# Performance work log

Hardware: AMD Instinct MI355X
Metric: run time of the kernel (lower is better)

The kernel has to match this reference:

```python
import math
import jax
import jax.numpy as jnp
from jax import lax

D_MODEL = 1024
BATCH = 2
SEQ = 8192
DEPTH = 2

GRID_W = 64
CTX_LEN = 256
EPS = 1e-6
F32 = jnp.float32

F_GROUPS = 4
F_GROUP_DIM = D_MODEL // 16
F_WIDTH = F_GROUPS * F_GROUP_DIM
DA_HEADS = 4
DA_QK_DIM = D_MODEL // 16
DA_V_DIM = 2 * DA_QK_DIM
DA_QK_WIDTH = DA_HEADS * 2 * DA_QK_DIM
DA_WIDTH = DA_HEADS * DA_V_DIM
ATT_SCALE = DA_QK_DIM ** -0.5
QBLOCK = 128
ROPE_BASE = 10000.0
CV_WIDTH = D_MODEL // 4
CONV_TAPS = 31
POOL_WINDOWS = (2, 4, 8, 16)
P_GROUP_DIM = D_MODEL // 16
P_WIDTH = len(POOL_WINDOWS) * P_GROUP_DIM
N_BRANCH = 4
D_FF = ((8 * D_MODEL // 3 + 127) // 128) * 128
FFN_TAPS = 3

OFF_F = 0
OFF_Q = OFF_F + F_WIDTH
OFF_K = OFF_Q + DA_QK_WIDTH
OFF_V = OFF_K + DA_QK_WIDTH
OFF_C = OFF_V + DA_WIDTH
OFF_P = OFF_C + 2 * CV_WIDTH
OFF_G = OFF_P + P_WIDTH
IN_WIDTH = OFF_G + N_BRANCH * D_MODEL


def rmsnorm(x, g):
    xf = x.astype(F32)
    y = xf * lax.rsqrt(jnp.mean(xf * xf, axis=-1, keepdims=True) + EPS)
    return (y * g.astype(F32)).astype(x.dtype)


def layernorm(x, g, b):
    xf = x.astype(F32)
    mu = jnp.mean(xf, axis=-1, keepdims=True)
    var = jnp.mean(jnp.square(xf - mu), axis=-1, keepdims=True)
    return ((xf - mu) * lax.rsqrt(var + EPS) * g.astype(F32) + b.astype(F32)).astype(x.dtype)


def dwconv(x, w, b):
    taps = w.shape[0]
    pad = (taps - 1) // 2
    y = lax.conv_general_dilated(x, w[:, None, :].astype(x.dtype), (1,), [(pad, taps - 1 - pad)],
                                 dimension_numbers=('NWC', 'WIO', 'NWC'),
                                 feature_group_count=x.shape[-1])
    return y + b


def axial_tables(rows, dtype):
    nf = DA_QK_DIM // 4
    inv = ROPE_BASE ** (-jnp.arange(nf, dtype=F32) / nf)
    r = jnp.repeat(jnp.arange(rows, dtype=F32), GRID_W)
    col = jnp.tile(jnp.arange(GRID_W, dtype=F32), rows)
    ar = r[:, None] * inv
    ac = col[:, None] * inv
    sh = (rows * GRID_W, 1, 1, nf)
    return (jnp.cos(ar).reshape(sh).astype(dtype), jnp.sin(ar).reshape(sh).astype(dtype),
            jnp.cos(ac).reshape(sh).astype(dtype), jnp.sin(ac).reshape(sh).astype(dtype))


def rot_half(x, cos, sin):
    m = x.shape[-1] // 2
    x1, x2 = x[..., :m], x[..., m:]
    return jnp.concatenate([x1 * cos - x2 * sin, x2 * cos + x1 * sin], axis=-1)


def axial_rope(x, rope):
    cos_r, sin_r, cos_c, sin_c = rope
    n = x.shape[-1] // 2
    return jnp.concatenate([rot_half(x[..., :n], cos_r, sin_r), rot_half(x[..., n:], cos_c, sin_c)], axis=-1)


def diff_attention(q, k, v, lam):
    b, lq = q.shape[0], q.shape[1]
    nb = lq // QBLOCK
    qb = (q * ATT_SCALE).reshape(b, nb, QBLOCK, DA_HEADS, 2, DA_QK_DIM).swapaxes(0, 1)

    def block(qi):
        s = jnp.einsum('bqhmd,bkhmd->bhmqk', qi, k).astype(F32)
        pr = jax.nn.softmax(s, axis=-1)
        w = pr[:, :, 0] - lam * pr[:, :, 1]
        return jnp.einsum('bhqk,bkhd->bqhd', w.astype(v.dtype), v)

    o = lax.map(block, qb)
    return o.swapaxes(0, 1).reshape(b, lq, DA_HEADS, DA_V_DIM)


def fourier_mix(u):
    b, l, _ = u.shape
    ug = u.astype(F32).reshape(b, l, F_GROUPS, F_GROUP_DIM)
    y = jnp.real(jnp.fft.fft2(ug, axes=(1, 3), norm='ortho'))
    return y.reshape(b, l, F_WIDTH).astype(u.dtype)


def conformer_conv(u, dw_w, dw_b, ln_g, ln_b):
    a, gt = jnp.split(u, 2, axis=-1)
    z = a * jax.nn.sigmoid(gt)
    z = dwconv(z, dw_w, dw_b)
    z = layernorm(z, ln_g, ln_b)
    return jax.nn.silu(z)


def multiscale_pool(u, pool_w, pool_scale):
    b, l, _ = u.shape
    uf = u.astype(F32)
    csum = jnp.concatenate([jnp.zeros((b, 1, P_WIDTH), F32), jnp.cumsum(uf, axis=1)], axis=1)
    t = jnp.arange(l)
    means = []
    for g, win in enumerate(POOL_WINDOWS):
        lo = jnp.clip(t - win // 2, 0, l - 1)
        hi = jnp.clip(t + win - win // 2 - 1, 0, l - 1)
        cs = csum[..., g * P_GROUP_DIM:(g + 1) * P_GROUP_DIM]
        cnt = (hi - lo + 1).astype(F32)[None, :, None]
        means.append((cs[:, hi + 1] - cs[:, lo]) / cnt)
    d = (jnp.concatenate(means, axis=-1) - uf).astype(u.dtype)
    d = d.reshape(b, l, len(POOL_WINDOWS), P_GROUP_DIM)
    y = jnp.einsum('blgc,gcd->blgd', d, pool_w).reshape(b, l, P_WIDTH)
    return y * pool_scale


def token_mixer(p, k_ctx, v_ctx, rope, lam, lam_init, subln_g, conv_dw_w, conv_dw_b, conv_ln_g, conv_ln_b,
                pool_w, pool_scale, wo_f, wo_a, wo_c, wo_p, w_out):
    b, l, _ = p.shape
    u_f = p[..., OFF_F:OFF_Q]
    q = p[..., OFF_Q:OFF_K].reshape(b, l, DA_HEADS, 2, DA_QK_DIM)
    k = p[..., OFF_K:OFF_V].reshape(b, l, DA_HEADS, 2, DA_QK_DIM)
    v = p[..., OFF_V:OFF_C].reshape(b, l, DA_HEADS, DA_V_DIM)
    u_c = p[..., OFF_C:OFF_P]
    u_p = p[..., OFF_P:OFF_G]
    gates = jax.nn.sigmoid(p[..., OFF_G:].astype(F32)).astype(p.dtype).reshape(b, l, N_BRANCH, D_MODEL)
    if rope is None:
        keys, vals = k, v
    else:
        q = axial_rope(q, rope)
        keys = jnp.concatenate([k_ctx, axial_rope(k, rope)], axis=1)
        vals = jnp.concatenate([v_ctx, v], axis=1)
    o_a = diff_attention(q, keys, vals, lam)
    o_a = (rmsnorm(o_a, subln_g) * (1.0 - lam_init)).reshape(b, l, DA_WIDTH)
    y = (gates[:, :, 0] * (fourier_mix(u_f) @ wo_f)
         + gates[:, :, 1] * (o_a @ wo_a)
         + gates[:, :, 2] * (conformer_conv(u_c, conv_dw_w, conv_dw_b, conv_ln_g, conv_ln_b) @ wo_c)
         + gates[:, :, 3] * (multiscale_pool(u_p, pool_w, pool_scale) @ wo_p))
    return y @ w_out


def conv_ffn(h, w_up, dw_w, dw_b, w_down):
    val, gt = jnp.split(h @ w_up, 2, axis=-1)
    gt = jax.nn.gelu(dwconv(gt, dw_w, dw_b), approximate=False)
    return (val * gt) @ w_down


def setup_inputs(seed: int = 0) -> dict:
    key = jax.random.key(seed)
    ks = jax.random.split(key, 30)

    def nrm(i, shape, s):
        return jax.random.normal(ks[i], shape, F32) * s

    L, D = DEPTH, D_MODEL
    return {
        "x": nrm(0, (BATCH, SEQ, D), 1.0),
        "c": nrm(1, (BATCH, D), 1.0),
        "ctx": nrm(2, (BATCH, CTX_LEN, D), 1.0),
        "c_ctx": nrm(3, (D,), 1.0),
        "norm1_g": 1.0 + nrm(4, (L, D), 0.02),
        "norm2_g": 1.0 + nrm(5, (L, D), 0.02),
        "ada_w": nrm(6, (L, D, 6 * D), 0.5 * D ** -0.5),
        "ada_b": nrm(7, (L, 6 * D), 0.02),
        "w_in": nrm(8, (L, D, IN_WIDTH), D ** -0.5),
        "lam_q1": nrm(9, (L, DA_QK_DIM), 0.1),
        "lam_k1": nrm(10, (L, DA_QK_DIM), 0.1),
        "lam_q2": nrm(11, (L, DA_QK_DIM), 0.1),
        "lam_k2": nrm(12, (L, DA_QK_DIM), 0.1),
        "subln_g": 1.0 + nrm(13, (L, DA_V_DIM), 0.02),
        "conv_dw_w": nrm(14, (L, CONV_TAPS, CV_WIDTH), CONV_TAPS ** -0.5),
        "conv_dw_b": nrm(15, (L, CV_WIDTH), 0.02),
        "conv_ln_g": 1.0 + nrm(16, (L, CV_WIDTH), 0.02),
        "conv_ln_b": nrm(17, (L, CV_WIDTH), 0.02),
        "pool_w": nrm(18, (L, len(POOL_WINDOWS), P_GROUP_DIM, P_GROUP_DIM), P_GROUP_DIM ** -0.5),
        "pool_scale": 1.0 + nrm(19, (L, P_WIDTH), 0.02),
        "wo_f": nrm(20, (L, F_WIDTH, D), F_WIDTH ** -0.5),
        "wo_a": nrm(21, (L, DA_WIDTH, D), DA_WIDTH ** -0.5),
        "wo_c": nrm(22, (L, CV_WIDTH, D), CV_WIDTH ** -0.5),
        "wo_p": nrm(23, (L, P_WIDTH, D), P_WIDTH ** -0.5),
        "w_out": nrm(24, (L, D, D), D ** -0.5),
        "w_up": nrm(25, (L, D, 2 * D_FF), D ** -0.5),
        "ffn_dw_w": nrm(26, (L, FFN_TAPS, D_FF), FFN_TAPS ** -0.5),
        "ffn_dw_b": nrm(27, (L, D_FF), 0.02),
        "w_down": nrm(28, (L, D_FF, D), D_FF ** -0.5),
        "final_g": 1.0 + nrm(29, (D,), 0.02),
    }


def reference(x, c, ctx, c_ctx, norm1_g, norm2_g, ada_w, ada_b, w_in, lam_q1, lam_k1, lam_q2, lam_k2,
              subln_g, conv_dw_w, conv_dw_b, conv_ln_g, conv_ln_b, pool_w, pool_scale, wo_f, wo_a, wo_c,
              wo_p, w_out, w_up, ffn_dw_w, ffn_dw_b, w_down, final_g):
    b = x.shape[0]
    n_ctx = ctx.shape[1]
    rows = x.shape[1] // GRID_W
    rope = axial_tables(rows, x.dtype)
    for l in range(DEPTH):
        last = l == DEPTH - 1
        lam_init = 0.8 - 0.6 * math.exp(-0.3 * l)
        lam = (jnp.exp(jnp.sum(lam_q1[l].astype(F32) * lam_k1[l].astype(F32)))
               - jnp.exp(jnp.sum(lam_q2[l].astype(F32) * lam_k2[l].astype(F32))) + lam_init)
        mod_x = (jax.nn.silu(c) @ ada_w[l] + ada_b[l])[:, None, :]
        mod_c = (jax.nn.silu(c_ctx) @ ada_w[l] + ada_b[l])[None, None, :]
        sh1, sc1, g1, sh2, sc2, g2 = jnp.split(mod_x, 6, axis=-1)
        csh1, csc1, cg1, csh2, csc2, cg2 = jnp.split(mod_c, 6, axis=-1)

        hc = rmsnorm(ctx, norm1_g[l]) * (1.0 + csc1) + csh1
        if last:
            kv_c = hc @ w_in[l][:, OFF_K:OFF_C]
        else:
            pc = hc @ w_in[l]
            kv_c = pc[..., OFF_K:OFF_C]
        k_c = kv_c[..., :DA_QK_WIDTH].reshape(b, n_ctx, DA_HEADS, 2, DA_QK_DIM)
        v_c = kv_c[..., DA_QK_WIDTH:].reshape(b, n_ctx, DA_HEADS, DA_V_DIM)

        hx = rmsnorm(x, norm1_g[l]) * (1.0 + sc1) + sh1
        x = x + g1 * token_mixer(hx @ w_in[l], k_c, v_c, rope, lam, lam_init, subln_g[l], conv_dw_w[l],
                                 conv_dw_b[l], conv_ln_g[l], conv_ln_b[l], pool_w[l], pool_scale[l],
                                 wo_f[l], wo_a[l], wo_c[l], wo_p[l], w_out[l])
        hx2 = rmsnorm(x, norm2_g[l]) * (1.0 + sc2) + sh2
        x = x + g2 * conv_ffn(hx2, w_up[l], ffn_dw_w[l], ffn_dw_b[l], w_down[l])

        if not last:
            ctx = ctx + cg1 * token_mixer(pc, None, None, None, lam, lam_init, subln_g[l], conv_dw_w[l],
                                          conv_dw_b[l], conv_ln_g[l], conv_ln_b[l], pool_w[l], pool_scale[l],
                                          wo_f[l], wo_a[l], wo_c[l], wo_p[l], w_out[l])
            hc2 = rmsnorm(ctx, norm2_g[l]) * (1.0 + csc2) + csh2
            ctx = ctx + cg2 * conv_ffn(hc2, w_up[l], ffn_dw_w[l], ffn_dw_b[l], w_down[l])
    return rmsnorm(x, final_g)
```

## Files before the change

### kernel.hip

```cpp
#include <hip/hip_runtime.h>
#include <cstdio>
#include <cstdint>

#define LAS __attribute__((address_space(3)))
#define GAS __attribute__((address_space(1)))
typedef unsigned short bf16_t;
typedef short bf16x8 __attribute__((ext_vector_type(8)));
typedef short s16x4 __attribute__((ext_vector_type(4)));
typedef float f32x2 __attribute__((ext_vector_type(2)));
typedef float f32x4 __attribute__((ext_vector_type(4)));
typedef float f32x16 __attribute__((ext_vector_type(16)));
typedef unsigned u32x2 __attribute__((ext_vector_type(2)));
typedef unsigned u32x4 __attribute__((ext_vector_type(4)));

#ifndef ATT_V
#define ATT_V 2
#endif
#ifndef MK_N_LAUNCHES
#define MK_N_LAUNCHES 1
#endif

constexpr int DM = 1024, SEQ = 8192, NBATCH = 2, CTXL = 256;
constexpr int ML = NBATCH * SEQ;
constexpr int MC = NBATCH * CTXL;
// ... 647 lines not shown

__device__ __forceinline__ int vkey(int g) { const int s_ = g >> 5, kk = ((s_ >> 2) << 3) | ((g >> 2) & 7); return (kk & ~0xC) | ((kk & 4) << 1) | ((kk & 8) >> 1); }
template <int VAR>
__device__ __forceinline__ void attn_unit(const bf16_t* __restrict__ Qb, const bf16_t* __restrict__ Kh, const bf16_t* __restrict__ Vh, int nkeys,
                                          bf16_t* __restrict__ Ob, float lam, float osc, const float* __restrict__ sg, char* lds, const int tid) {
  const int wid = __builtin_amdgcn_readfirstlane(tid >> 6), lane = tid & 63, r32 = lane & 31, hi = lane >> 5;
  const int comp = wid >> 2, qw = wid & 3, kcol = comp * 128;
  const lds_ptr L3 = (lds_ptr)(unsigned)(uintptr_t)lds;
  float* ws = (float*)(lds + 3 * SHM_K + 3 * SHM_V) + wid * 64; float* li_l = ws; float* al_l = ws + 32;
  float mhat = 0.f, l_reg = 0.f; f32x16 o[4] = {}; bf16x8 qr[4]; f32x16 negm = {};
  const bf16_t* Qw = Qb + (long)(qw * QBLK + r32) * LDQ + comp * 64 + hi * 8;
#pragma unroll
  for (int d0 = 0; d0 < 4; ++d0) qr[d0] = *reinterpret_cast<const bf16x8*>(Qw + d0 * 16);
  const int sr = tid >> 4, sc = (tid & 15) * 8;
  const int kr0 = 4 * wid + (lane >> 4), kr1 = kr0 + 32;
  const bf16_t* ksrc0 = Kh + (long)kr0 * LDQ + (((lane & 15) ^ (kr0 & 7)) << 3); const bf16_t* ksrc1 = Kh + (long)kr1 * LDQ + (((lane & 15) ^ (kr1 & 7)) << 3);
  const int g0_ = 64 * wid + lane, g1_ = g0_ + 512;
  const int vk0 = vkey(g0_), vk1 = vkey(g1_);
  const bf16_t* vsrc0 = Vh + (long)vk0 * LDQ + ((g0_ >> 5) & 3) * 32 + (g0_ & 3) * 8; const bf16_t* vsrc1 = Vh + (long)vk1 * LDQ + ((g1_ >> 5) & 3) * 32 + (g1_ & 3) * 8;
  const unsigned kd0 = (unsigned)(uintptr_t)lds + wid * 1024, kd1 = kd0 + 8192, vd0 = (unsigned)(uintptr_t)lds + 3 * SHM_K + wid * 1024, vd1 = vd0 + 8192;
  lds_cptr kq[4];
#pragma unroll
  for (int d0 = 0; d0 < 4; ++d0) kq[d0] = L3 + r32 * 256 + ((kcol + d0 * 32 + hi * 16) ^ ((r32 & 7) << 4));
  const lds_cptr vp0 = L3 + 3 * SHM_K + v_rd_base(lane);
#define GLDS(src, dst) __builtin_amdgcn_global_load_lds((const unsigned*)(src), (__attribute__((address_space(3))) unsigned*)(dst), 16, 0, 0)
#define DMAK(t, slot) do { if constexpr (!(VAR & 8)) { GLDS(ksrc0 + (long)(t) * KVBLK * LDQ, (unsigned)__builtin_amdgcn_readfirstlane(kd0 + (slot) * SHM_K)); GLDS(ksrc1 + (long)(t) * KVBLK * LDQ, (unsigned)__builtin_amdgcn_readfirstlane(kd1 + (slot) * SHM_K)); } } while (0)
#define DMAV(t, off) do { if constexpr (!(VAR & 8)) { GLDS(vsrc0 + (long)(t) * KVBLK * LDQ, (unsigned)__builtin_amdgcn_readfirstlane(vd0 + (off))); GLDS(vsrc1 + (long)(t) * KVBLK * LDQ, (unsigned)__builtin_amdgcn_readfirstlane(vd1 + (off))); } } while (0)
#ifndef ATT_PRIO
#define ATT_PRIO 1
#endif
#define PRIO(x) do { if (ATT_PRIO == 1) __builtin_amdgcn_s_setprio(x); } while (0)
#define PRIO1(x) do { if (ATT_PRIO == 2) __builtin_amdgcn_s_setprio(x); } while (0)
#define VMW() asm volatile("s_waitcnt vmcnt(0)" ::: "memory")
#define BARW(n) do { asm volatile("s_waitcnt vmcnt(" #n ") lgkmcnt(0)" ::: "memory"); __builtin_amdgcn_s_barrier(); asm volatile("" ::: "memory"); } while (0)
  f32x16 pA0, pA1, pB0, pB1; u32x4 pw0 = {}, pw1 = {}, pw2 = {}, pw3 = {}; const int NT = nkeys / KVBLK; bool resc = false;
#define KF(KOFF, d0, half) ldk(kq[d0] + (KOFF) + 8192 * (half))
#define PKA(P, B, A0, A1) do { if constexpr (!(VAR & 1)) { A0 = cvt2bf(P[B + 0], P[B + 1]); A1 = cvt2bf(P[B + 2], P[B + 3]); sacc += P[B + 0]; sacc += P[B + 1]; sacc += P[B + 2]; sacc += P[B + 3]; } } while (0)
#define PKB(P, B, A0, A1, PW) do { if constexpr (!(VAR & 1)) { const unsigned b0_ = cvt2bf(P[B + 4], P[B + 5]), b1_ = cvt2bf(P[B + 6], P[B + 7]); \
    auto r0_ = __builtin_amdgcn_permlane32_swap(A0, b0_, false, false); auto r1_ = __builtin_amdgcn_permlane32_swap(A1, b1_, false, false); \
    PW = (u32x4){r0_[0], r1_[0], r0_[1], r1_[1]}; sacc += P[B + 4]; sacc += P[B + 5]; sacc += P[B + 6]; sacc += P[B + 7]; } } while (0)
#define H1(C0, C1, P0, P1, KOFF, FIN) do { \
    float sacc = 0.f; unsigned a0_ = 0, a1_ = 0; \
    bf16x8 f0 = KF(KOFF, 0, 0), f1 = KF(KOFF, 0, 1), f2 = KF(KOFF, 1, 0); SBAR(); \
    MF(C0, f0, qr[0], negm); { f0 = KF(KOFF, 1, 1); if (FIN) PKA(P0, 0, a0_, a1_); } SBAR(); \
    MF(C1, f1, qr[0], negm); { f1 = KF(KOFF, 2, 0); if (FIN) PKB(P0, 0, a0_, a1_, pw0); } SBAR(); \
    MF(C0, f2, qr[1], C0);   { f2 = KF(KOFF, 2, 1); if (FIN) PKA(P0, 8, a0_, a1_); } SBAR(); \
    MF(C1, f0, qr[1], C1);   { f0 = KF(KOFF, 3, 0); if (FIN) PKB(P0, 8, a0_, a1_, pw1); } SBAR(); \
    MF(C0, f1, qr[2], C0);   { f1 = KF(KOFF, 3, 1); if (FIN) PKA(P1, 0, a0_, a1_); } SBAR(); \
    MF(C1, f2, qr[2], C1);   { if (FIN) PKB(P1, 0, a0_, a1_, pw2); } SBAR(); \
    MF(C0, f0, qr[3], C0);   { if (FIN) PKA(P1, 8, a0_, a1_); } SBAR(); \
    MF(C1, f1, qr[3], C1);   { if (FIN) PKB(P1, 8, a0_, a1_, pw3); } SBAR(); \
    if (FIN) { auto rr_ = __builtin_amdgcn_permlane32_swap(__float_as_uint(sacc), __float_as_uint(sacc), false, false); l_reg += __uint_as_float(rr_[0]) + __uint_as_float(rr_[1]); } \
  } while (0)
#define VRD(VOFF, ks, d0, LO, HI) do { LO = vtr(vp0 + (VOFF) + v_rd_off(d0, ks, 0)); HI = vtr(vp0 + (VOFF) + v_rd_off(d0, ks, 1)); } while (0)
#define PAF(k) __builtin_bit_cast(bf16x8, pw##k)
#define MX3(a, b, c) ((VAR & 2) ? (a) : fmaxf(fmaxf((a), (b)), (c)))
#define EX(X, i) do { if constexpr (!(VAR & 2)) X[i] = __builtin_amdgcn_exp2f(X[i]); } while (0)
#define PIN2(X, Y) asm volatile("" : "+v"(X), "+v"(Y))
#define H2(C0, C1, VOFF, DOPV, FIRST) do { \
    s16x4 l0, h0, l1, h1, l2, h2; float ma, mb, rm; \
    if (DOPV) { VRD(VOFF, 0, 0, l0, h0); VRD(VOFF, 0, 1, l1, h1); VRD(VOFF, 0, 2, l2, h2); } SBAR(); \
    if (DOPV) { MF(o[0], PAF(0), VF(l0, h0), o[0]); VRD(VOFF, 0, 3, l0, h0); } ma = MX3(C0[0], C0[1], C1[0]); mb = MX3(C0[2], C0[3], C1[1]); ma = MX3(ma, C1[2], C1[3]); mb = MX3(mb, C0[4], C0[5]); SBAR(); \
    if (DOPV) { MF(o[1], PAF(0), VF(l1, h1), o[1]); VRD(VOFF, 1, 0, l1, h1); } ma = MX3(ma, C0[6], C0[7]); mb = MX3(mb, C1[4], C1[5]); ma = MX3(ma, C1[6], C1[7]); mb = MX3(mb, C0[8], C0[9]); SBAR(); \
    if (DOPV) { MF(o[2], PAF(0), VF(l2, h2), o[2]); VRD(VOFF, 1, 1, l2, h2); } ma = MX3(ma, C0[10], C0[11]); mb = MX3(mb, C1[8], C1[9]); ma = MX3(ma, C1[10], C1[11]); mb = MX3(mb, C0[12], C0[13]); SBAR(); \
    if (DOPV) { MF(o[3], PAF(0), VF(l0, h0), o[3]); VRD(VOFF, 1, 2, l0, h0); } ma = MX3(ma, C0[14], C0[15]); mb = MX3(mb, C1[12], C1[13]); ma = MX3(ma, C1[14], C1[15]); rm = fmaxf(ma, mb); SBAR(); \
    if (DOPV) { MF(o[0], PAF(1), VF(l1, h1), o[0]); VRD(VOFF, 1, 3, l1, h1); } \
    { auto rr_ = __builtin_amdgcn_permlane32_swap(__float_as_uint(rm), __float_as_uint(rm), false, false); rm = fmaxf(__uint_as_float(rr_[0]), __uint_as_float(rr_[1])); } SBAR(); \
// ... 186 lines not shown
            __builtin_amdgcn_fence(__ATOMIC_ACQUIRE, "agent");
            asm volatile("s_waitcnt vmcnt(0)" ::: "memory");
        }
    }
    __syncthreads();
}
__device__ __forceinline__ float wave_sum(float v) {
    v += swz_xor<1>(v); v += swz_xor<2>(v); v += swz_xor<4>(v); v += swz_xor<8>(v); v += swz_xor<16>(v);
    auto rr = __builtin_amdgcn_permlane32_swap(__float_as_uint(v), __float_as_uint(v), false, false);
    return __uint_as_float(rr[0]) + __uint_as_float(rr[1]);
}
__device__ __forceinline__ unsigned pk2(float lo, float hi) { return cvt2bf(lo, hi); }

template <int MAP  >
__device__ __forceinline__ void transpose_item(const float* W, int Nsrc, int coff, bf16_t* WT, int ldw, int koff, int nblk, LAS float* scr, int item, int lane) {
    const int kb = item / nblk, nb = item % nblk, k0 = 64 * kb, n0 = 32 * nb;
    const int nd = n0 + (lane & 31); const int scol = MAP ? in_map(nd) : nd + coff;
    float wv[32];
#pragma unroll
    for (int i = 0; i < 32; ++i) wv[i] = W[(size_t)(k0 + 2 * i + (lane >> 5)) * Nsrc + scol];
#pragma unroll
    for (int i = 0; i < 32; ++i) scr[(2 * i + (lane >> 5)) * 33 + (lane & 31)] = wv[i];
    asm volatile("s_waitcnt lgkmcnt(0)" ::: "memory");
    const int c = lane & 7;
#pragma unroll
    for (int j = 0; j < 4; ++j) { const int n = (lane >> 3) + 8 * j; const LAS float* s = scr + (8 * c) * 33 + n;
        u32x4 o; o.x = pk2(s[0 * 33], s[1 * 33]); o.y = pk2(s[2 * 33], s[3 * 33]); o.z = pk2(s[4 * 33], s[5 * 33]); o.w = pk2(s[6 * 33], s[7 * 33]);
        *(u32x4*)(WT + (size_t)(n0 + n) * ldw + koff + k0 + 8 * c) = o; }
    asm volatile("s_waitcnt lgkmcnt(0)" ::: "memory");
}
struct WSrc { const float *w_in, *wo_f, *wo_a, *wo_c, *wo_p, *w_out, *w_up, *w_down; };
constexpr int IT_A = 16 * 208;
constexpr int IT_B0 = 4 * 32, IT_B1 = 8 * 32, IT_B2 = 4 * 32, IT_B3 = 4 * 32, IT_B4 = 16 * 32, IT_B5 = 16 * 88, IT_B6 = 16 * 88, IT_B7 = 44 * 32;
constexpr int IT_B = IT_B0 + IT_B1 + IT_B2 + IT_B3 + IT_B4 + IT_B5 + IT_B6 + IT_B7;
__device__ __forceinline__ void convert_A(const WSrc& S, unsigned char* ws, LAS float* scr, int gw, int NGW, int lane) {
    for (int it = gw; it < IT_A; it += NGW) transpose_item<1>(S.w_in, NIN, 0, (bf16_t*)(ws + WS_WA), 1024, 0, 208, scr, it, lane);
}
__device__ __forceinline__ void convert_B(const WSrc& S, unsigned char* ws, LAS float* scr, int gw, int NGW, int lane) {
    for (int it = gw; it < IT_B; it += NGW) { int r = it;
        if (r < IT_B0) { transpose_item<0>(S.wo_f, 1024, 0, (bf16_t*)(ws + WS_WCAT), KCAT, 0, 32, scr, r, lane); continue; } r -= IT_B0;
        if (r < IT_B1) { transpose_item<0>(S.wo_a, 1024, 0, (bf16_t*)(ws + WS_WCAT), KCAT, 256, 32, scr, r, lane); continue; } r -= IT_B1;
        if (r < IT_B2) { transpose_item<0>(S.wo_c, 1024, 0, (bf16_t*)(ws + WS_WCAT), KCAT, 768, 32, scr, r, lane); continue; } r -= IT_B2;
        if (r < IT_B3) { transpose_item<0>(S.wo_p, 1024, 0, (bf16_t*)(ws + WS_WCAT), KCAT, 1024, 32, scr, r, lane); continue; } r -= IT_B3;
        if (r < IT_B4) { transpose_item<0>(S.w_out, 1024, 0, (bf16_t*)(ws + WS_WOUT), 1024, 0, 32, scr, r, lane); continue; } r -= IT_B4;
        if (r < IT_B5) { transpose_item<0>(S.w_up, 2 * DFF, DFF, (bf16_t*)(ws + WS_WUPG), 1024, 0, 88, scr, r, lane); continue; } r -= IT_B5;
        if (r < IT_B6) { transpose_item<0>(S.w_up, 2 * DFF, 0, (bf16_t*)(ws + WS_WUPV), 1024, 0, 88, scr, r, lane); continue; } r -= IT_B6;
        transpose_item<0>(S.w_down, 1024, 0, (bf16_t*)(ws + WS_WDN), DFF, 0, 32, scr, r, lane);
    }
}

__device__ __forceinline__ void mod_phase(const float* c, const float* c_ctx, const float* ada_w, const float* ada_b, float* MOD, LAS unsigned char* lds, int vcu, int G, int tid, int wave, int lane) {
    LAS float* sil = (LAS float*)lds;
    LAS float* red = (LAS float*)(lds + 12288);
    for (int i = tid; i < 3072; i += 512) { const float v = i < 2048 ? c[i] : c_ctx[i - 2048]; sil[i] = v * sigm(v); }
    __syncthreads();
    for (int item = vcu; item < 192; item += G) {
        const int l = item / 96, n = (item % 96) * 64 + lane;
        const float* W = ada_w + (size_t)l * 1024 * 6144 + n;
        float a0 = 0.f, a1 = 0.f, a2 = 0.f;
        for (int k = wave * 128; k < wave * 128 + 128; k += 64) { float w[64];
#pragma unroll
            for (int i = 0; i < 64; ++i) w[i] = W[(size_t)(k + i) * 6144];
#pragma unroll
            for (int i = 0; i < 64; ++i) { a0 += sil[k + i] * w[i]; a1 += sil[1024 + k + i] * w[i]; a2 += sil[2048 + k + i] * w[i]; } }
        red[(wave * 3 + 0) * 64 + lane] = a0; red[(wave * 3 + 1) * 64 + lane] = a1; red[(wave * 3 + 2) * 64 + lane] = a2;
        __syncthreads();
        if (wave < 3) { float s = ada_b[l * 6144 + n];
#pragma unroll
            for (int w = 0; w < 8; ++w) s += red[(w * 3 + wave) * 64 + lane];
            MOD[(size_t)(l * 3 + wave) * 6144 + n] = s; }
        __syncthreads();
    }
}
__device__ __forceinline__ void tables_phase(float* ROPE, f32x2* TW, int gt, int NGT) {
    for (int i = gt; i < 192 * 16; i += NGT) { const int pos = i >> 4, f = i & 15; const float inv = powf(10000.0f, -(float)f / 16.0f); const float ang = (float)(pos < 128 ? pos : pos - 128) * inv;
        float s, c; sincosf(ang, &s, &c); ROPE[pos * 32 + f] = c; ROPE[pos * 32 + 16 + f] = s; }
    for (int i = gt; i < 8192; i += NGT) { float s, c; sincospif((float)i * (1.0f / 4096.0f), &s, &c); TW[i] = (f32x2){c, -s}; }
}

template <bool LATBF>
// ... 222 lines not shown
    for (int r = gw; r < MC; r += NGW) {
#pragma unroll
        for (int j = 0; j < 4; ++j) { const int col = 4 * lane + 256 * j; f32x4 y = {0.f, 0.f, 0.f, 0.f};
#pragma unroll
            for (int sl = 0; sl < 5; ++sl) { const int b = sl == 0 ? 0 : sl <= 2 ? 1 : sl - 1;
                const f32x4 p = *(const f32x4*)(slab + (size_t)sl * 512 * 1024 + (size_t)r * 1024 + col); const unsigned q = *(const unsigned*)(Gc + (size_t)r * 4096 + b * 1024 + col);
                y[0] += p[0] * (float)(q & 255u); y[1] += p[1] * (float)((q >> 8) & 255u); y[2] += p[2] * (float)((q >> 16) & 255u); y[3] += p[3] * (float)(q >> 24); }
            y = y * (1.0f / 255.0f);
            u32x2 w; w.x = pk2(y[0], y[1]); w.y = pk2(y[2], y[3]); *(u32x2*)(Yc + (size_t)r * 1024 + col) = w; }
    }
}
constexpr int NPHASE = 22;
struct Args { const float* in[30]; float* out; unsigned char* ws; int ph_lo, ph_hi, li, pad; };
__global__ void __launch_bounds__(512, 2) __attribute__((amdgpu_waves_per_eu(2, 2))) fwd_kernel(Args args) {
    extern __shared__ __attribute__((aligned(16))) unsigned char lds[];
    LAS unsigned char* L = (LAS unsigned char*)lds;
    volatile LAS unsigned* MISC = (volatile LAS unsigned*)(L + MISC_OFF);
    const int tid0 = threadIdx.x; const int wave0 = __builtin_amdgcn_readfirstlane(tid0 >> 6);
    const int G = gridDim.x, bx0 = blockIdx.x, vcu0 = (G % 8 == 0) ? (bx0 % 8) * (G / 8) + bx0 / 8 : bx0;
    const int NGW = G * 8;
    gu32* ctl = (gu32*)(args.ws + WS_CTL);
    for (int u = tid0; u < (LDS_BYTES - LDSCTL_OFF) / 4; u += 512) ((LAS unsigned*)(L + LDSCTL_OFF))[u] = 0u;
    __syncthreads();
    volatile LAS unsigned long long* PT = (volatile LAS unsigned long long*)(L + PT_OFF);
    if (tid0 < 32) PT[tid0] = ((const __attribute__((address_space(4))) unsigned long long*)__builtin_amdgcn_kernarg_segment_ptr())[tid0];
    __syncthreads();
#define FRESH() int tid, vcu = vcu0, bx = bx0; asm volatile("v_mbcnt_lo_u32_b32 %0, -1, 0\n\tv_mbcnt_hi_u32_b32 %0, -1, %0" : "=v"(tid)); tid += wave0 * 64; asm volatile("" : "+v"(tid), "+s"(vcu), "+s"(bx)); const int lane = tid & 63, wave = __builtin_amdgcn_readfirstlane(tid >> 6), gw = vcu * 8 + wave; (void)lane; (void)gw; (void)bx; \
    LAS float* scr = (LAS float*)(L + wave * 16384); (void)scr;
#define PTR(i) ((const float*)(const GAS float*)ldptr(PT, (i)))
#define OUTP ((float*)(GAS float*)ldptr(PT, 30))
#define WSP ((unsigned char*)(GAS unsigned char*)ldptr(PT, 31))
    XcdBarrier bar; bar.bar = (unsigned*)(ctl + CW_BAR) + args.li * XCD_BAR_WORDS; bar.x = 0; bar.st = nullptr;
    if (MK_N_LAUNCHES != NPHASE) bar = xcd_barrier_post((unsigned*)(ctl + CW_BAR) + args.li * XCD_BAR_WORDS, MISC + 8);
#define GRID_BAR() do { if (MK_N_LAUNCHES == NPHASE) { if (tid0 == 0) __hip_atomic_store(ctl + CW_TMO, 0xBADBA0u, RLX_AGENT); } else { xcd_barrier(bar); } } while (0)
    const int lo = args.ph_lo, hi = args.ph_hi;
#ifndef PHASE_MASK
#define PHASE_MASK 0xFFF
#endif
#ifndef ATTM
#define ATTM 3
#endif
#ifndef X1REP
#define X1REP 0
#endif
#ifndef X1M
#define X1M 31
#endif
#define PH_EN(kind) ((PHASE_MASK >> (kind)) & 1)
#ifndef REP_MASK
#define REP_MASK 0
#endif
#define NREP(kind) (((REP_MASK >> (kind)) & 1) ? 2 : 1)
#define IN(k) (lo <= (k) && (k) < hi)
#define BOTH(k) (IN(k) && IN((k) + 1))
#define WSRC(S, l) WSrc S; S.w_in = PTR(8) + (size_t)(l) * 1024 * NIN; S.wo_f = PTR(20) + (size_t)(l) * 256 * 1024; S.wo_a = PTR(21) + (size_t)(l) * 512 * 1024; \
    S.wo_c = PTR(22) + (size_t)(l) * 256 * 1024; S.wo_p = PTR(23) + (size_t)(l) * 256 * 1024; S.w_out = PTR(24) + (size_t)(l) * 1024 * 1024; \
    S.w_up = PTR(25) + (size_t)(l) * 1024 * 2 * DFF; S.w_down = PTR(28) + (size_t)(l) * DFF * 1024;
#define ws WSP
#define MOD ((float*)(WSP + WS_MOD))
#define ROPE ((float*)(WSP + WS_ROPE))
#define TW ((f32x2*)(WSP + WS_TW))
#define XC ((float*)(WSP + WS_XC))
#define HX ((bf16_t*)(WSP + WS_HX))
#define FA ((f32x2*)(WSP + WS_FA))
#define Qb ((bf16_t*)(WSP + WS_Q))
#define Kb ((bf16_t*)(WSP + WS_K))
#define Vb ((bf16_t*)(WSP + WS_V))
#define Yb ((bf16_t*)(WSP + WS_Y))
#define Gb (WSP + WS_G)
#define ACAT ((bf16_t*)(WSP + WS_ACAT))
#define UF ((bf16_t*)(WSP + WS_UF))
#define ZG ((bf16_t*)(WSP + WS_ZG))
#define UP ((bf16_t*)(WSP + WS_UP))
#define GT ((bf16_t*)(WSP + WS_GT))
#define Hb ((bf16_t*)(WSP + WS_H))

    for (int rep = 0; rep < NREP(0); ++rep) if (PH_EN(0) && IN(0)) { FRESH();
        mod_phase(PTR(1), PTR(3), PTR(6), PTR(7), MOD, L, vcu, G, tid, wave, lane);
        tables_phase(ROPE, TW, vcu * 512 + tid, G * 512);
        for (int i = vcu * 512 + tid; i < MC * DM / 4; i += G * 512) ((f32x4*)XC)[i] = ((const f32x4*)PTR(2))[i];
        WSRC(S0, 0); convert_A(S0, ws, scr, gw, NGW, lane); convert_B(S0, ws, scr, gw, NGW, lane);
        if (BOTH(0)) GRID_BAR();
    }
#pragma nounroll
    for (int l = 0; l < 2; ++l) {
        const int pb = 1 + 10 * l;
#define mod (MOD + l * 3 * 6144)
#define XBF ((bf16_t*)OUTP)
#define xc ((l == 0) ? PTR(2) : (const float*)XC)
        const int Mact = (l == 0) ? MT : ML;
        for (int rep = 0; rep < NREP(1); ++rep) if (PH_EN(1) && IN(pb)) { FRESH(); if (l == 0) norm_phase<false>(PTR(0), xc, MT, PTR(4) + l * DM, mod, 0, 1024, HX, gw, NGW, lane);
            else norm_phase<true>(XBF, xc, MT, PTR(4) + l * DM, mod, 0, 1024, HX, gw, NGW, lane, (const float*)Gb, 11, MOD + 2 * 6144 + 5120, XC);
            if (BOTH(pb)) GRID_BAR(); }
        for (int rep = 0; rep < NREP(2); ++rep) if (PH_EN(2) && IN(pb + 1)) { FRESH();
            pg8::Gemm g{HX, (const bf16_t*)(ws + WS_WA), MT, NIN, 1024}; pg8::StaticOrder S; S.init(MT, NIN, G, bx);
            pg8::EpiIn E{UF, ZG, UP, Qb, Kb, Vb, Gb, ROPE};
            pg8::gemm_phase<pg8::EpiIn, pg8::StaticOrder, true, true>(L, g, S, E, tid);
            if (BOTH(pb + 1)) GRID_BAR();
        }
        for (int rep = 0; rep < NREP(3); ++rep) if (PH_EN(3) && IN(pb + 2)) { FRESH();
            for (int r1 = 0; r1 < ((X1REP & 1) ? 2 : 1); ++r1) if (X1M & 1) fft1_phase(UF, TW, (unsigned*)FA, L, vcu, G, tid, wave, lane);
            for (int r1 = 0; r1 < ((X1REP & 2) ? 2 : 1); ++r1) if (X1M & 2) for (int it = vcu; it < Mact / 64; it += G) conv_item(it, ZG, PTR(14) + l * 31 * 256, PTR(15) + l * 256, PTR(16) + l * 256, PTR(17) + l * 256, ACAT, L, tid, wave, lane);
            for (int r1 = 0; r1 < ((X1REP & 4) ? 2 : 1); ++r1) if (X1M & 4) pool_phase(UP, PTR(18) + l * 4 * 4096, PTR(19) + l * 256, ACAT, Mact / 64, (vcu + 248) % G, L, G, tid, wave, lane);
            if ((X1M & 8) && l == 0) for (int it = (vcu + 224) % G; it < 32; it += G) ctxdft_item(it, UF, ACAT, L, tid, wave, lane);
            if (l == 0) {
                const float lam_init = 0.2f;
                const float d1 = wave_sum(PTR(9)[lane] * PTR(10)[lane]), d2 = wave_sum(PTR(11)[lane] * PTR(12)[lane]);
                const float lam = __builtin_bit_cast(float, __builtin_amdgcn_readfirstlane(__builtin_bit_cast(int, expf(d1) - expf(d2) + lam_init)));
                for (int v = (vcu + 200) % G; v < 16; v += G) { const int b = v >> 3, h = (v >> 1) & 3, row0 = ML + b * CTXL + (v & 1) * 128;
                    att2::attn_unit<0>(Qb + (size_t)row0 * 512 + h * 128, Kb + (size_t)b * KVL * 512 + h * 128, Vb + (size_t)b * KVL * 512 + h * 128, CTXL,
                                       ACAT + (size_t)row0 * KCAT + 256 + h * 128, lam, 1.0f - lam_init, PTR(13), (char*)lds, tid); }
            }
            if (BOTH(pb + 2)) GRID_BAR();
        }
        for (int rep = 0; rep < NREP(4); ++rep) if (PH_EN(4) && IN(pb + 3)) { FRESH();
            { WSRC(S1, 1);
              if (l == 0) convert_A(S1, ws, scr, gw, NGW, lane); else convert_B(S1, ws, scr, gw, NGW, lane); }
            if (ATTM & 1) fft2_phase((const unsigned*)FA, ACAT, L, vcu, G, tid, wave, lane);
            const float lam_init = (l == 0) ? 0.2f : 0.35550906759096926f;
            const float d1 = wave_sum(PTR(9)[l * 64 + lane] * PTR(10)[l * 64 + lane]), d2 = wave_sum(PTR(11)[l * 64 + lane] * PTR(12)[l * 64 + lane]);
            const float lam = __builtin_bit_cast(float, __builtin_amdgcn_readfirstlane(__builtin_bit_cast(int, expf(d1) - expf(d2) + lam_init)));
            const int nun = 512;
            if (ATTM & 2) for (int u = vcu; u < nun; u += G) {
                int b, h, row0, nkeys;
                if (u < 512) { const int x = (u & 255) >> 5, qb = (u & 31) + 32 * (u >> 8); b = x >> 2; h = x & 3; row0 = b * SEQ + qb * 128; nkeys = KVL; }
                else { const int v = u - 512; b = v >> 3; h = (v >> 1) & 3; row0 = ML + b * CTXL + (v & 1) * 128; nkeys = CTXL; }
#if ATT_V == 2
                att2::attn_unit<0>(Qb + (size_t)row0 * 512 + h * 128,
#else
                att::attn_unit<0>(Qb + (size_t)row0 * 512 + h * 128,
#endif
                               Kb + (size_t)b * KVL * 512 + h * 128, Vb + (size_t)b * KVL * 512 + h * 128, nkeys,
                               ACAT + (size_t)row0 * KCAT + 256 + h * 128, lam, 1.0f - lam_init, PTR(13) + l * 128, (char*)lds, tid);
            }
            if (l == 0) {
                pg8::Gemm gc{ACAT + (size_t)ML * KCAT, (const bf16_t*)(ws + WS_WCAT), MC, 1024, 256, KCAT}; pg8::BranchSliceOrder Sc{G, bx};
                pg8::EpiSlab Ec{(float*)UF};
                pg8::gemm_phase<pg8::EpiSlab, pg8::BranchSliceOrder, true, true>(L, gc, Sc, Ec, tid);
            }
#if defined(ATT_PROBE)
            int tid2 = tid, vcu2 = vcu; asm volatile("" : "+v"(tid2), "+s"(vcu2));
            for (int u = vcu2; u < 512; u += G) {
                const int x = (u & 255) >> 5, qb = (u & 31) + 32 * (u >> 8), b = x >> 2, h = x & 3, row0 = b * SEQ + qb * 128;
                att2::attn_unit<ATT_PROBE>(Qb + (size_t)row0 * 512 + h * 128, Kb + (size_t)b * KVL * 512 + h * 128, Vb + (size_t)b * KVL * 512 + h * 128, KVL,
                               Hb + (size_t)row0 * KCAT + 256 + h * 128, lam, 1.0f - lam_init, PTR(13) + l * 128, (char*)lds, tid2);
            }
#endif
            if (BOTH(pb + 3)) GRID_BAR();
        }
        for (int rep = 0; rep < NREP(5); ++rep) if (PH_EN(5) && IN(pb + 4)) { FRESH();
            if (l == 0) ctx_gate_combine((const float*)UF, Gb + (size_t)ML * 4096, Yb + (size_t)ML * 1024, gw, NGW, lane);
            pg8::Gemm g{ACAT, (const bf16_t*)(ws + WS_WCAT), ML, 1024, KCAT}; pg8::StaticOrder S; S.init(ML, 1024, G, bx);
            pg8::EpiBranch E{Gb, Yb};
            pg8::gemm_phase<pg8::EpiBranch, pg8::StaticOrder, true, true>(L, g, S, E, tid);
            if (BOTH(pb + 4)) GRID_BAR();
        }
        for (int rep = 0; rep < (l == 0 ? NREP(6) : 1); ++rep) if (PH_EN(6) && IN(pb + 5)) { FRESH();
            pg8::Gemm g{Yb, (const bf16_t*)(ws + WS_WOUT), ML, 1024, 1024}; pg8::StaticOrder S; S.init(ML, 1024, G, bx);
            pg8::EpiRes E{l == 0 ? PTR(0) : (const float*)nullptr, XBF, xc, XBF, XC, mod, 2048};
            pg8::gemm_phase<pg8::EpiRes, pg8::StaticOrder, true, true>(L, g, S, E, tid);
            if (l == 0) {
                pg8::Gemm gc{Yb + (size_t)ML * 1024, (const bf16_t*)(ws + WS_WOUT), MC, 1024, 256, 1024}; pg8::SplitKOrder Sc{4, 256, G, bx};
                pg8::EpiSlab Ec{(float*)Gb};
                pg8::gemm_phase<pg8::EpiSlab, pg8::SplitKOrder, true, true>(L, gc, Sc, Ec, tid);
            }
            if (BOTH(pb + 5)) GRID_BAR();
        }
        for (int rep = 0; rep < NREP(7); ++rep) if (PH_EN(7) && IN(pb + 6)) { FRESH(); if (l == 0) norm_phase<true>(XBF, XC, Mact, PTR(5) + l * DM, mod, 3072, 4096, HX, gw, NGW, lane, (const float*)Gb, 4, mod + 2 * 6144 + 2048, XC);
            else norm_phase<true>(XBF, XC, Mact, PTR(5) + l * DM, mod, 3072, 4096, HX, gw, NGW, lane);
            if (BOTH(pb + 6)) GRID_BAR(); }
        for (int rep = 0; rep < NREP(8); ++rep) if (PH_EN(8) && IN(pb + 7)) { FRESH();
            pg8::Gemm g{HX, (const bf16_t*)(ws + WS_WUPG), Mact, DFF, 1024}; pg8::StaticOrder S; S.init(Mact, DFF, G, bx);
            pg8::EpiBf E{GT, DFF};
            pg8::gemm_phase<pg8::EpiBf, pg8::StaticOrder, true, true>(L, g, S, E, tid);
            if (BOTH(pb + 7)) GRID_BAR();
        }
        for (int rep = 0; rep < NREP(9); ++rep) if (PH_EN(9) && IN(pb + 8)) { FRESH();
            pg8::Gemm g{HX, (const bf16_t*)(ws + WS_WUPV), Mact, DFF, 1024}; pg8::StaticOrder S; S.init(Mact, DFF, G, bx);
            pg8::EpiVal E{GT, Hb, PTR(26) + l * 3 * DFF, PTR(27) + l * DFF};
            pg8::gemm_phase<pg8::EpiVal, pg8::StaticOrder, true, true>(L, g, S, E, tid);
            if (BOTH(pb + 8)) GRID_BAR();
        }
        if (PH_EN(10) && IN(pb + 9)) { FRESH();
            pg8::Gemm g{Hb, (const bf16_t*)(ws + WS_WDN), ML, 1024, DFF}; pg8::StaticOrder S; S.init(ML, 1024, G, bx);
            pg8::EpiRes E{(const float*)nullptr, XBF, XC, l == 0 ? XBF : HX, XC, mod, 5120};
            pg8::gemm_phase<pg8::EpiRes, pg8::StaticOrder, true, true>(L, g, S, E, tid);
            if (l == 0) {
                pg8::Gemm gc{Hb + (size_t)ML * DFF, (const bf16_t*)(ws + WS_WDN), MC, 1024, 256, DFF}; pg8::SplitKOrder Sc{11, 256, G, bx};
                pg8::EpiSlab Ec{(float*)Gb};
                pg8::gemm_phase<pg8::EpiSlab, pg8::SplitKOrder, true, true>(L, gc, Sc, Ec, tid);
            }
            if (BOTH(pb + 9)) GRID_BAR();
        }
    }
    if (PH_EN(11) && IN(21)) { FRESH(); final_norm_phase(HX, OUTP, PTR(29), gw, NGW, lane); }
#undef IN
#undef BOTH
#undef mod
#undef XBF
#undef xc
#undef ws
#undef MOD
#undef ROPE
#undef TW
#undef XC
#undef HX
#undef FA
#undef Qb
#undef Kb
#undef Vb
#undef Yb
#undef Gb
#undef ACAT
#undef UF
#undef ZG
#undef UP
#undef GT
#undef Hb
#undef PTR
#undef OUTP
#undef WSP
}

extern "C" void kernel_launch(void* const* d_in, const int* in_sizes, int n_in, void* d_out, int out_size, void* d_ws, size_t ws_size, hipStream_t stream) {
    static int grid = 0;
    if (grid == 0) {
        if (n_in != 30 || in_sizes[0] != ML * DM || out_size != ML * DM || ws_size < WS_END) {
            fprintf(stderr, "kernel_launch: unexpected shapes: n_in %d in0 %d out %d ws %zu (need >= %zu)\n", n_in, n_in > 0 ? in_sizes[0] : -1, out_size, ws_size, (size_t)WS_END); grid = -1; return; }
        int dev = 0, cus = 0, per_cu = 0;
        if (hipGetDevice(&dev) != hipSuccess || hipDeviceGetAttribute(&cus, hipDeviceAttributeMultiprocessorCount, dev) != hipSuccess) { grid = -1; return; }
        if (hipFuncSetAttribute((const void*)fwd_kernel, hipFuncAttributeMaxDynamicSharedMemorySize, LDS_BYTES) != hipSuccess) { fprintf(stderr, "kernel_launch: hipFuncSetAttribute failed\n"); grid = -1; return; }
        if (hipOccupancyMaxActiveBlocksPerMultiprocessor(&per_cu, (const void*)fwd_kernel, 512, LDS_BYTES) != hipSuccess || per_cu < 1) {
            fprintf(stderr, "kernel_launch: occupancy query reports %d blocks per CU\n", per_cu); (void)hipGetLastError(); grid = -1; return; }
        grid = cus;
// ... 13 lines not shown
```

Baseline: 2.601 ms.

## Overlap next-layer weight conversion with GEMM tail-wave idle blocks

Removes the weight transpose/convert from the start of the mixer phase. Instead, blocks left idle in the partial last wave of the input-projection and up-projection GEMMs convert the next layer's weights. To avoid overwriting weights that are still in use, layer-1 w_in and w_up copies go to scratch space in the upper part of the output buffer. This hides conversion work in GEMM tail slack, at the cost of extra buffer aliasing and more complex scheduling. It also adds two experimental macro switches, a barrier skip and a doubled grid barrier, both off by default.

```diff
diff --git a/kernel.hip b/kernel.hip
--- a/kernel.hip
+++ b/kernel.hip
@@ -703,7 +703,7 @@
 #define PRIO(x) do { if (ATT_PRIO == 1) __builtin_amdgcn_s_setprio(x); } while (0)
 #define PRIO1(x) do { if (ATT_PRIO == 2) __builtin_amdgcn_s_setprio(x); } while (0)
 #define VMW() asm volatile("s_waitcnt vmcnt(0)" ::: "memory")
-#define BARW(n) do { asm volatile("s_waitcnt vmcnt(" #n ") lgkmcnt(0)" ::: "memory"); __builtin_amdgcn_s_barrier(); asm volatile("" ::: "memory"); } while (0)
+#define BARW(n) do { asm volatile("s_waitcnt vmcnt(" #n ") lgkmcnt(0)" ::: "memory"); if constexpr (!(VAR & 32)) __builtin_amdgcn_s_barrier(); asm volatile("" ::: "memory"); } while (0)
   f32x16 pA0, pA1, pB0, pB1; u32x4 pw0 = {}, pw1 = {}, pw2 = {}, pw3 = {}; const int NT = nkeys / KVBLK; bool resc = false;
 #define KF(KOFF, d0, half) ldk(kq[d0] + (KOFF) + 8192 * (half))
 #define PKA(P, B, A0, A1) do { if constexpr (!(VAR & 1)) { A0 = cvt2bf(P[B + 0], P[B + 1]); A1 = cvt2bf(P[B + 2], P[B + 3]); sacc += P[B + 0]; sacc += P[B + 1]; sacc += P[B + 2]; sacc += P[B + 3]; } } while (0)
@@ -956,20 +956,22 @@
 struct WSrc { const float *w_in, *wo_f, *wo_a, *wo_c, *wo_p, *w_out, *w_up, *w_down; };
 constexpr int IT_A = 16 * 208;
 constexpr int IT_B0 = 4 * 32, IT_B1 = 8 * 32, IT_B2 = 4 * 32, IT_B3 = 4 * 32, IT_B4 = 16 * 32, IT_B5 = 16 * 88, IT_B6 = 16 * 88, IT_B7 = 44 * 32;
-constexpr int IT_B = IT_B0 + IT_B1 + IT_B2 + IT_B3 + IT_B4 + IT_B5 + IT_B6 + IT_B7;
-__device__ __forceinline__ void convert_A(const WSrc& S, unsigned char* ws, LAS float* scr, int gw, int NGW, int lane) {
-    for (int it = gw; it < IT_A; it += NGW) transpose_item<1>(S.w_in, NIN, 0, (bf16_t*)(ws + WS_WA), 1024, 0, 208, scr, it, lane);
-}
-__device__ __forceinline__ void convert_B(const WSrc& S, unsigned char* ws, LAS float* scr, int gw, int NGW, int lane) {
-    for (int it = gw; it < IT_B; it += NGW) { int r = it;
-        if (r < IT_B0) { transpose_item<0>(S.wo_f, 1024, 0, (bf16_t*)(ws + WS_WCAT), KCAT, 0, 32, scr, r, lane); continue; } r -= IT_B0;
-        if (r < IT_B1) { transpose_item<0>(S.wo_a, 1024, 0, (bf16_t*)(ws + WS_WCAT), KCAT, 256, 32, scr, r, lane); continue; } r -= IT_B1;
-        if (r < IT_B2) { transpose_item<0>(S.wo_c, 1024, 0, (bf16_t*)(ws + WS_WCAT), KCAT, 768, 32, scr, r, lane); continue; } r -= IT_B2;
-        if (r < IT_B3) { transpose_item<0>(S.wo_p, 1024, 0, (bf16_t*)(ws + WS_WCAT), KCAT, 1024, 32, scr, r, lane); continue; } r -= IT_B3;
-        if (r < IT_B4) { transpose_item<0>(S.w_out, 1024, 0, (bf16_t*)(ws + WS_WOUT), 1024, 0, 32, scr, r, lane); continue; } r -= IT_B4;
-        if (r < IT_B5) { transpose_item<0>(S.w_up, 2 * DFF, DFF, (bf16_t*)(ws + WS_WUPG), 1024, 0, 88, scr, r, lane); continue; } r -= IT_B5;
-        if (r < IT_B6) { transpose_item<0>(S.w_up, 2 * DFF, 0, (bf16_t*)(ws + WS_WUPV), 1024, 0, 88, scr, r, lane); continue; } r -= IT_B6;
-        transpose_item<0>(S.w_down, 1024, 0, (bf16_t*)(ws + WS_WDN), DFF, 0, 32, scr, r, lane);
+constexpr int ITU_CAT = IT_A, ITU_DN = ITU_CAT + IT_B0 + IT_B1 + IT_B2 + IT_B3 + IT_B4, ITU_UPG = ITU_DN + IT_B7, ITU_UPV = ITU_UPG + IT_B5, ITU_END = ITU_UPV + IT_B6;
+struct WDst { bf16_t *wa, *wcat, *wout, *wdn, *wupg, *wupv; };
+template <int MASK  >
+__device__ __forceinline__ void convert_items(const WSrc& S, const WDst& D, LAS float* scr, int lo, int hi, int wi, int nw, int lane) {
+    for (int it = lo + wi; it < hi; it += nw) { int r = it;
+        if (MASK & 1) { if (r < IT_A) { transpose_item<1>(S.w_in, NIN, 0, D.wa, 1024, 0, 208, scr, r, lane); continue; } } r -= IT_A;
+        if (MASK & 2) {
+            if (r < IT_B0) { transpose_item<0>(S.wo_f, 1024, 0, D.wcat, KCAT, 0, 32, scr, r, lane); continue; } r -= IT_B0;
+            if (r < IT_B1) { transpose_item<0>(S.wo_a, 1024, 0, D.wcat, KCAT, 256, 32, scr, r, lane); continue; } r -= IT_B1;
+            if (r < IT_B2) { transpose_item<0>(S.wo_c, 1024, 0, D.wcat, KCAT, 768, 32, scr, r, lane); continue; } r -= IT_B2;
+            if (r < IT_B3) { transpose_item<0>(S.wo_p, 1024, 0, D.wcat, KCAT, 1024, 32, scr, r, lane); continue; } r -= IT_B3;
+            if (r < IT_B4) { transpose_item<0>(S.w_out, 1024, 0, D.wout, 1024, 0, 32, scr, r, lane); continue; } r -= IT_B4;
+        } else r -= IT_B0 + IT_B1 + IT_B2 + IT_B3 + IT_B4;
+        if (MASK & 4) { if (r < IT_B7) { transpose_item<0>(S.w_down, 1024, 0, D.wdn, DFF, 0, 32, scr, r, lane); continue; } } r -= IT_B7;
+        if (MASK & 8) { if (r < IT_B5) { transpose_item<0>(S.w_up, 2 * DFF, DFF, D.wupg, 1024, 0, 88, scr, r, lane); continue; } } r -= IT_B5;
+        if (MASK & 16) { if (r < IT_B6) transpose_item<0>(S.w_up, 2 * DFF, 0, D.wupv, 1024, 0, 88, scr, r, lane); }
     }
 }
 
@@ -1258,7 +1260,10 @@
 #define WSP ((unsigned char*)(GAS unsigned char*)ldptr(PT, 31))
     XcdBarrier bar; bar.bar = (unsigned*)(ctl + CW_BAR) + args.li * XCD_BAR_WORDS; bar.x = 0; bar.st = nullptr;
     if (MK_N_LAUNCHES != NPHASE) bar = xcd_barrier_post((unsigned*)(ctl + CW_BAR) + args.li * XCD_BAR_WORDS, MISC + 8);
-#define GRID_BAR() do { if (MK_N_LAUNCHES == NPHASE) { if (tid0 == 0) __hip_atomic_store(ctl + CW_TMO, 0xBADBA0u, RLX_AGENT); } else { xcd_barrier(bar); } } while (0)
+#ifndef BARX2
+#define BARX2 0
+#endif
+#define GRID_BAR() do { if (MK_N_LAUNCHES == NPHASE) { if (tid0 == 0) __hip_atomic_store(ctl + CW_TMO, 0xBADBA0u, RLX_AGENT); } else { xcd_barrier(bar); if (BARX2) xcd_barrier(bar); } } while (0)
     const int lo = args.ph_lo, hi = args.ph_hi;
 #ifndef PHASE_MASK
 #define PHASE_MASK 0xFFF
@@ -1283,6 +1288,14 @@
     S.wo_c = PTR(22) + (size_t)(l) * 256 * 1024; S.wo_p = PTR(23) + (size_t)(l) * 256 * 1024; S.w_out = PTR(24) + (size_t)(l) * 1024 * 1024; \
     S.w_up = PTR(25) + (size_t)(l) * 1024 * 2 * DFF; S.w_down = PTR(28) + (size_t)(l) * DFF * 1024;
 #define ws WSP
+#define OUTHI ((unsigned char*)OUTP + 32 * MiB)
+#define WA1 ((bf16_t*)OUTHI)
+#define WUPG1 ((bf16_t*)(OUTHI + 13 * MiB))
+#define WUPV1 ((bf16_t*)(OUTHI + 13 * MiB + (size_t)2816 * 1024 * 2))
+#define WDST0 {(bf16_t*)(ws + WS_WA), (bf16_t*)(ws + WS_WCAT), (bf16_t*)(ws + WS_WOUT), (bf16_t*)(ws + WS_WDN), (bf16_t*)(ws + WS_WUPG), (bf16_t*)(ws + WS_WUPV)}
+#define WDST1 {WA1, (bf16_t*)(ws + WS_WCAT), (bf16_t*)(ws + WS_WOUT), (bf16_t*)(ws + WS_WDN), WUPG1, WUPV1}
+#define TAIL_CONVERT(MASK, nwg_, lo_, hi_) do { const int rem_ = (nwg_) % G; if (rem_ == 0 || bx >= rem_) { __syncthreads(); WSRC(S1, 1); const WDst D1 = WDST1; \
+        convert_items<MASK>(S1, D1, scr, (lo_), (hi_), (rem_ ? bx - rem_ : bx) * 8 + wave, (rem_ ? G - rem_ : G) * 8, lane); } } while (0)
 #define MOD ((float*)(WSP + WS_MOD))
 #define ROPE ((float*)(WSP + WS_ROPE))
 #define TW ((f32x2*)(WSP + WS_TW))
@@ -1305,7 +1318,7 @@
         mod_phase(PTR(1), PTR(3), PTR(6), PTR(7), MOD, L, vcu, G, tid, wave, lane);
         tables_phase(ROPE, TW, vcu * 512 + tid, G * 512);
         for (int i = vcu * 512 + tid; i < MC * DM / 4; i += G * 512) ((f32x4*)XC)[i] = ((const f32x4*)PTR(2))[i];
-        WSRC(S0, 0); convert_A(S0, ws, scr, gw, NGW, lane); convert_B(S0, ws, scr, gw, NGW, lane);
+        WSRC(S0, 0); { const WDst D0 = WDST0; convert_items<31>(S0, D0, scr, 0, ITU_END, gw, NGW, lane); }
         if (BOTH(0)) GRID_BAR();
     }
 #pragma nounroll
@@ -1319,9 +1332,10 @@
             else norm_phase<true>(XBF, xc, MT, PTR(4) + l * DM, mod, 0, 1024, HX, gw, NGW, lane, (const float*)Gb, 11, MOD + 2 * 6144 + 5120, XC);
             if (BOTH(pb)) GRID_BAR(); }
         for (int rep = 0; rep < NREP(2); ++rep) if (PH_EN(2) && IN(pb + 1)) { FRESH();
-            pg8::Gemm g{HX, (const bf16_t*)(ws + WS_WA), MT, NIN, 1024}; pg8::StaticOrder S; S.init(MT, NIN, G, bx);
+            pg8::Gemm g{HX, l == 0 ? (const bf16_t*)(ws + WS_WA) : (const bf16_t*)WA1, MT, NIN, 1024}; pg8::StaticOrder S; S.init(MT, NIN, G, bx);
             pg8::EpiIn E{UF, ZG, UP, Qb, Kb, Vb, Gb, ROPE};
             pg8::gemm_phase<pg8::EpiIn, pg8::StaticOrder, true, true>(L, g, S, E, tid);
+            TAIL_CONVERT(7, (MT / 256) * (NIN / 256), l == 0 ? 0 : ITU_CAT, l == 0 ? IT_A : ITU_UPG);
             if (BOTH(pb + 1)) GRID_BAR();
         }
         for (int rep = 0; rep < NREP(3); ++rep) if (PH_EN(3) && IN(pb + 2)) { FRESH();
@@ -1340,8 +1354,6 @@
             if (BOTH(pb + 2)) GRID_BAR();
         }
         for (int rep = 0; rep < NREP(4); ++rep) if (PH_EN(4) && IN(pb + 3)) { FRESH();
-            { WSRC(S1, 1);
-              if (l == 0) convert_A(S1, ws, scr, gw, NGW, lane); else convert_B(S1, ws, scr, gw, NGW, lane); }
             if (ATTM & 1) fft2_phase((const unsigned*)FA, ACAT, L, vcu, G, tid, wave, lane);
             const float lam_init = (l == 0) ? 0.2f : 0.35550906759096926f;
             const float d1 = wave_sum(PTR(9)[l * 64 + lane] * PTR(10)[l * 64 + lane]), d2 = wave_sum(PTR(11)[l * 64 + lane] * PTR(12)[l * 64 + lane]);
@@ -1396,15 +1408,17 @@
             else norm_phase<true>(XBF, XC, Mact, PTR(5) + l * DM, mod, 3072, 4096, HX, gw, NGW, lane);
             if (BOTH(pb + 6)) GRID_BAR(); }
         for (int rep = 0; rep < NREP(8); ++rep) if (PH_EN(8) && IN(pb + 7)) { FRESH();
-            pg8::Gemm g{HX, (const bf16_t*)(ws + WS_WUPG), Mact, DFF, 1024}; pg8::StaticOrder S; S.init(Mact, DFF, G, bx);
+            pg8::Gemm g{HX, l == 0 ? (const bf16_t*)(ws + WS_WUPG) : (const bf16_t*)WUPG1, Mact, DFF, 1024}; pg8::StaticOrder S; S.init(Mact, DFF, G, bx);
             pg8::EpiBf E{GT, DFF};
             pg8::gemm_phase<pg8::EpiBf, pg8::StaticOrder, true, true>(L, g, S, E, tid);
+            if (l == 0) TAIL_CONVERT(8, (MT / 256) * (DFF / 256), ITU_UPG, ITU_UPV);
             if (BOTH(pb + 7)) GRID_BAR();
         }
         for (int rep = 0; rep < NREP(9); ++rep) if (PH_EN(9) && IN(pb + 8)) { FRESH();
-            pg8::Gemm g{HX, (const bf16_t*)(ws + WS_WUPV), Mact, DFF, 1024}; pg8::StaticOrder S; S.init(Mact, DFF, G, bx);
+            pg8::Gemm g{HX, l == 0 ? (const bf16_t*)(ws + WS_WUPV) : (const bf16_t*)WUPV1, Mact, DFF, 1024}; pg8::StaticOrder S; S.init(Mact, DFF, G, bx);
             pg8::EpiVal E{GT, Hb, PTR(26) + l * 3 * DFF, PTR(27) + l * DFF};
             pg8::gemm_phase<pg8::EpiVal, pg8::StaticOrder, true, true>(L, g, S, E, tid);
+            if (l == 0) TAIL_CONVERT(16, (MT / 256) * (DFF / 256), ITU_UPV, ITU_END);
             if (BOTH(pb + 8)) GRID_BAR();
         }
         if (PH_EN(10) && IN(pb + 9)) { FRESH();
@@ -1426,6 +1440,13 @@
 #undef XBF
 #undef xc
 #undef ws
+#undef OUTHI
+#undef WA1
+#undef WUPG1
+#undef WUPV1
+#undef WDST0
+#undef WDST1
+#undef TAIL_CONVERT
 #undef MOD
 #undef ROPE
 #undef TW
```

Result: no change. 2.585 ms (-0.6%).
